# Kernel optimization log

Measured on AMD Instinct MI355X. Metric: run time of the kernel, lower is better.

## Reference

```python
"""Two-layer interleaved hybrid decoder trunk (causal).

Layer 0: sandwich-normed dilated sliding-window attention (LongNet mixture of
dilations, T5 relative bias) + sandwich-normed SwiGLU FFN.
Layer 1: sandwich-normed HGRN2 gated linear recurrence (chunkwise form) +
sandwich-normed SwiGLU FFN.

Inputs: x (BATCH, SEQ, D_MODEL) float32 plus learned parameters.
Output: (BATCH, SEQ, D_MODEL).
"""
import math
import jax, jax.numpy as jnp
from jax import lax

D_MODEL = 4096
BATCH = 2
SEQ = 8192
DEPTH = 2

N_MIXERS = 2
RMS_EPS = 1e-6

DILATED_GROUPS = ((128, 1), (512, 4), (2048, 16))
N_GROUPS = 3
ATTN_HEAD_DIM = 128
ATTN_HEADS_PER_GROUP = 16
ATTN_HEADS = N_GROUPS * ATTN_HEADS_PER_GROUP
ATTN_BLOCK = 128
NEG_INF = -1e30

NUM_BUCKETS = 32
MAX_EXACT = 16
REL_MAX_DISTANCE = 2048

HG_HEAD_DIM = 128
HG_HEADS = D_MODEL // HG_HEAD_DIM
HG_CHUNK = 64

D_FF = -(-8 * D_MODEL // (3 * 256)) * 256


def rms_norm(x, gain):
    xf = x.astype(jnp.float32)
    y = xf * lax.rsqrt(jnp.mean(xf * xf, axis=-1, keepdims=True) + RMS_EPS)
    return (y * gain.astype(jnp.float32)).astype(x.dtype)


def t5_causal_bucket(dist):
    dist = jnp.maximum(dist, 0)
    log_ratio = jnp.log(jnp.maximum(dist, 1).astype(jnp.float32) / MAX_EXACT) / math.log(REL_MAX_DISTANCE / MAX_EXACT)
    large = MAX_EXACT + (log_ratio * (NUM_BUCKETS - MAX_EXACT)).astype(jnp.int32)
    large = jnp.minimum(large, NUM_BUCKETS - 1)
    return jnp.where(dist < MAX_EXACT, dist, large)


def dilated_window_group(q, k, v, rel_bias_g, window, dilation):
    '''One head group: query t attends to t, t-d, t-2d, ... down to t-window.
    q, k, v: (B, S, H, Dh); rel_bias_g: (NUM_BUCKETS, H).
    Returns out (B, S, H, Dh) and log softmax denominator (B, S, H).'''
    B, S, H, Dh = q.shape
    span = window // dilation
    n = S // dilation
    nb = -(-n // ATTN_BLOCK)
    n_pad = nb * ATTN_BLOCK

    def to_blocks(a):
        a = a.reshape(B, n, dilation, H, Dh).transpose(0, 3, 2, 1, 4)
        a = jnp.pad(a, ((0, 0), (0, 0), (0, 0), (0, n_pad - n), (0, 0)))
        return a.reshape(B, H, dilation, nb, ATTN_BLOCK, Dh)

    def with_prev(a):
        prev = jnp.pad(a, ((0, 0), (0, 0), (0, 0), (1, 0), (0, 0), (0, 0)))[:, :, :, :-1]
        return jnp.concatenate([prev, a], axis=-2)

    qb = to_blocks(q)
    kc = with_prev(to_blocks(k))
    vc = with_prev(to_blocks(v))

    qi = jnp.arange(ATTN_BLOCK)[:, None]
    ki = jnp.arange(2 * ATTN_BLOCK)[None, :]
    rel = qi - ki + ATTN_BLOCK
    band = (rel >= 0) & (rel <= span)
    valid = band[None] & ((jnp.arange(nb)[:, None, None] > 0) | (ki[None] >= ATTN_BLOCK))
    bias = rel_bias_g[t5_causal_bucket(rel * dilation)].astype(jnp.float32)
    bias = bias.transpose(2, 0, 1)[None, :, None, None]

    logits = jnp.einsum('bhrnqd,bhrnkd->bhrnqk', qb, kc, preferred_element_type=jnp.float32) * (Dh ** -0.5) + bias
    logits = jnp.where(valid, logits, NEG_INF)
    lse = jax.nn.logsumexp(logits, axis=-1)
    probs = jnp.exp(logits - lse[..., None])
    out = jnp.einsum('bhrnqk,bhrnkd->bhrnqd', probs.astype(v.dtype), vc, preferred_element_type=jnp.float32)
    out = out.reshape(B, H, dilation, n_pad, Dh)[:, :, :, :n].transpose(0, 3, 2, 1, 4).reshape(B, S, H, Dh)
    lse = lse.reshape(B, H, dilation, n_pad)[..., :n].transpose(0, 3, 2, 1).reshape(B, S, H)
    return out, lse


def dilated_attention_mixer(y, w_in, w_out, rel_bias):
    B, S, _ = y.shape
    proj = (y @ w_in).reshape(B, S, N_GROUPS, 3, ATTN_HEADS_PER_GROUP, ATTN_HEAD_DIM)
    outs, lses = [], []
    for g, (window, dilation) in enumerate(DILATED_GROUPS):
        cols = rel_bias[:, g * ATTN_HEADS_PER_GROUP:(g + 1) * ATTN_HEADS_PER_GROUP]
        o, l = dilated_window_group(proj[:, :, g, 0], proj[:, :, g, 1], proj[:, :, g, 2], cols, window, dilation)
        outs.append(o)
        lses.append(l)
    alpha = jax.nn.softmax(jnp.stack(lses), axis=0)
    merged = jnp.sum(alpha[..., None] * jnp.stack(outs), axis=0)
    return merged.reshape(B, S, ATTN_HEADS_PER_GROUP * ATTN_HEAD_DIM).astype(y.dtype) @ w_out


def hgrn2_chunk_recurrence(q, k, v, log_f):
    '''S_t = diag(f_t) S_{t-1} + k_t^T v_t ; o_t = q_t S_t, chunkwise.
    q, k, log_f: (B,H,S,Dk) float32; v: (B,H,S,Dv) float32.'''
    B, H, S, Dk = q.shape
    Dv = v.shape[-1]
    nc = S // HG_CHUNK
    mid = HG_CHUNK // 2

    def chunks(a):
        return a.reshape(B, H, nc, HG_CHUNK, a.shape[-1]).transpose(2, 0, 1, 3, 4)

    causal = jnp.tril(jnp.ones((HG_CHUNK, HG_CHUNK), dtype=bool))

    def step(state, inp):
        qc, kc, vc, gc = inp
        b = jnp.cumsum(gc, axis=-2)
        b_ref = b[..., mid - 1:mid, :]
        b_last = b[..., -1:, :]
        inter = jnp.einsum('bhtd,bhde->bhte', qc * jnp.exp(b), state)
        scores = jnp.einsum('bhtd,bhsd->bhts', qc * jnp.exp(b - b_ref), kc * jnp.exp(b_ref - b))
        intra = jnp.einsum('bhts,bhse->bhte', jnp.where(causal, scores, 0.0), vc)
        new_state = state * jnp.exp(b_last[..., 0, :])[..., None] + jnp.einsum('bhsd,bhse->bhde', kc * jnp.exp(b_last - b), vc)
        return new_state, inter + intra

    state0 = jnp.zeros((B, H, Dk, Dv), jnp.float32)
    _, out = lax.scan(step, state0, (chunks(q), chunks(k), chunks(v), chunks(log_f)))
    return out.transpose(1, 2, 0, 3, 4).reshape(B, H, S, Dv)


def hgrn2_mixer(y, w_in, lower_bound, out_gain, w_out):
    B, S, _ = y.shape
    proj = (y @ w_in).reshape(B, S, 4, HG_HEADS, HG_HEAD_DIM).astype(jnp.float32)
    q_raw, f_raw, i_raw, g_raw = proj[:, :, 0], proj[:, :, 1], proj[:, :, 2], proj[:, :, 3]
    lb = lower_bound.astype(jnp.float32).reshape(HG_HEADS, HG_HEAD_DIM)
    forget = lb + (1.0 - lb) * jax.nn.sigmoid(f_raw)
    log_f = jnp.log(forget)
    key = 1.0 - forget
    q = jax.nn.silu(q_raw) * (HG_HEAD_DIM ** -0.5)
    to_bhsd = lambda a: a.transpose(0, 2, 1, 3)
    o = hgrn2_chunk_recurrence(to_bhsd(q), to_bhsd(key), to_bhsd(i_raw), to_bhsd(log_f))
    o = rms_norm(o, out_gain).transpose(0, 2, 1, 3) * jax.nn.silu(g_raw)
    return o.reshape(B, S, HG_HEADS * HG_HEAD_DIM).astype(y.dtype) @ w_out


def swiglu_ffn(y, w_in, w_out):
    h = y @ w_in
    gate, up = h[..., :D_FF], h[..., D_FF:]
    return (jax.nn.silu(gate) * up) @ w_out


def setup_inputs(seed: int = 0) -> dict:
    key = jax.random.key(seed)
    ks = jax.random.split(key, 11)
    n_attn = (DEPTH + 1) // 2
    n_hg = DEPTH // 2
    attn_in_cols = N_GROUPS * 3 * ATTN_HEADS_PER_GROUP * ATTN_HEAD_DIM
    attn_out_rows = ATTN_HEADS_PER_GROUP * ATTN_HEAD_DIM
    hg_width = HG_HEADS * HG_HEAD_DIM

    def dense(k, shape, fan_in):
        return jax.random.normal(k, shape, jnp.float32) * (fan_in ** -0.5)

    return {
        'x': jax.random.normal(ks[0], (BATCH, SEQ, D_MODEL), jnp.float32),
        'norm_gains': 1.0 + 0.05 * jax.random.normal(ks[1], (DEPTH, 4, D_MODEL), jnp.float32),
        'rel_bias': 0.1 * jax.random.normal(ks[2], (NUM_BUCKETS, ATTN_HEADS), jnp.float32),
        'attn_w_in': dense(ks[3], (n_attn, D_MODEL, attn_in_cols), D_MODEL),
        'attn_w_out': dense(ks[4], (n_attn, attn_out_rows, D_MODEL), attn_out_rows),
        'hgrn_w_in': dense(ks[5], (n_hg, D_MODEL, 4 * hg_width), D_MODEL),
        'hgrn_lb_logits': 1.0 + 0.1 * jax.random.normal(ks[6], (DEPTH, hg_width), jnp.float32),
        'hgrn_out_gain': 1.0 + 0.05 * jax.random.normal(ks[7], (n_hg, HG_HEAD_DIM), jnp.float32),
        'hgrn_w_out': dense(ks[8], (n_hg, hg_width, D_MODEL), hg_width),
        'ffn_w_in': dense(ks[9], (DEPTH, D_MODEL, 2 * D_FF), D_MODEL),
        'ffn_w_out': dense(ks[10], (DEPTH, D_FF, D_MODEL), D_FF),
    }


def reference(x, norm_gains, rel_bias, attn_w_in, attn_w_out, hgrn_w_in, hgrn_lb_logits,
              hgrn_out_gain, hgrn_w_out, ffn_w_in, ffn_w_out):
    lb_probs = jax.nn.softmax(hgrn_lb_logits.astype(jnp.float32), axis=0)
    lower_bounds = jnp.cumsum(lb_probs, axis=0) - lb_probs[0]
    h = x
    for i in range(DEPTH):
        gains = norm_gains[i]
        y = rms_norm(h, gains[0])
        if i % N_MIXERS == 0:
            y = dilated_attention_mixer(y, attn_w_in[i // N_MIXERS], attn_w_out[i // N_MIXERS], rel_bias)
        else:
            y = hgrn2_mixer(y, hgrn_w_in[i // N_MIXERS], lower_bounds[i], hgrn_out_gain[i // N_MIXERS], hgrn_w_out[i // N_MIXERS])
        h = h + rms_norm(y, gains[1])
        y = swiglu_ffn(rms_norm(h, gains[2]), ffn_w_in[i], ffn_w_out[i])
        h = h + rms_norm(y, gains[3])
    return h
```

## Files before the change

kernel.hip:

```cpp
#include <hip/hip_runtime.h>
#include <cstdio>
#include <cstdint>
#ifndef PG8_WGM
#define PG8_WGM 8
#endif
#ifndef MK_FFO_ROT
#define MK_FFO_ROT 1
#endif
namespace pg8 {
#define PG8_LAS __attribute__((address_space(3)))
typedef unsigned short bf16_t;
typedef short bf16x8 __attribute__((ext_vector_type(8)));
typedef float f32x4 __attribute__((ext_vector_type(4)));
typedef unsigned u32x4 __attribute__((ext_vector_type(4)));
constexpr int BM = 256, BK = 64, HALF = 128, HTB = HALF * BK * 2  , STAGE_BYTES = 8 * HTB, NXCD = 8, WGM = PG8_WGM;

__host__ __device__ __forceinline__ int lds_byte(int r, int c) { const int st = (r >> 4) * 2 + (c >> 5), rr = r & 15, cc = c & 31, ob = rr * 64 + cc * 2; return st * 1024 + (ob ^ (((ob >> 9) & 1) << 5)); }
__host__ __device__ __forceinline__ void stage_rc(int b, int& R, int& C) { const int st = b / 1024, sb = b % 1024, swz = sb ^ (((sb >> 9) & 1) << 5); R = (st >> 1) * 16 + swz / 64; C = (st & 1) * 32 + (swz % 64) / 2; }
__host__ __device__ __forceinline__ int perm32(int rho) { const int n = rho >> 4, i = rho & 15; return 8 * (i >> 2) + 4 * n + (i & 3); }

struct Unit { int pm, pn; };
struct Gemm { const bf16_t* A; const bf16_t* Bt; int M, N, K; };

struct StaticOrder {
// ... 33 lines not shown
#else
    *(u32x4*)p = v;
#endif
}
__device__ __forceinline__ void st16(void* p, u32x4 v) {
#if MK_ST_SC1
    asm volatile("global_store_dwordx4 %0, %1, off sc1\n\ts_nop 1" :: "v"(p), "v"(v) : "memory");
#else
    *(u32x4*)p = v;
#endif
}
__device__ __forceinline__ float silu_f(float x) { return x * __builtin_amdgcn_rcpf(1.0f + __expf(-x)); }
template <bool I8> struct EpiBf16T {
    static constexpr bool PERM = true, AFTER_DRAIN = false;
    bf16_t* O; int ldc; int split_cols; size_t split_stride; int dil; const float* sa; const float* sw;
    __device__ __forceinline__ void operator()(const typename AccT<I8>::type (&acc)[2][2][4][2], const Unit& u, int wr, int wc, int fr, int fq) const {
        const int row0 = u.pm * BM + wr * 64 + fr; int colt = u.pn * BM; bf16_t* base = O; int sh = 0;
        if (split_cols) { const int t = colt / split_cols; base += (size_t)t * split_stride; colt -= t * split_cols; if (dil) sh = 2 * (t / 3); }
        const int col0 = colt + wc * 32 + 8 * fq;
        f32x4 swv[2][2];
#pragma unroll
        for (int bj = 0; bj < 2; ++bj)
#pragma unroll
            for (int n = 0; n < 2; ++n) swv[bj][n] = I8 ? *(const f32x4*)(sw + u.pn * BM + wc * 32 + 8 * fq + bj * HALF + 4 * n) : (f32x4){1.f, 1.f, 1.f, 1.f};
#pragma unroll
        for (int ai = 0; ai < 2; ++ai)
#pragma unroll
            for (int m = 0; m < 4; ++m) { int r = row0 + ai * HALF + m * 16; const float sr = I8 ? sa[r] : 1.f;
                if (sh) { const int tt = r & 8191; r = (r & ~8191) + ((tt & ((1 << sh) - 1)) << (13 - sh)) + (tt >> sh); }
                bf16_t* rowp = base + (size_t)r * ldc + col0;
#pragma unroll
                for (int bj = 0; bj < 2; ++bj) { f32x4 v0, v1;
#pragma unroll
                    for (int j = 0; j < 4; ++j) { v0[j] = I8 ? (float)acc[ai][bj][m][0][j] * (sr * swv[bj][0][j]) : (float)acc[ai][bj][m][0][j]; v1[j] = I8 ? (float)acc[ai][bj][m][1][j] * (sr * swv[bj][1][j]) : (float)acc[ai][bj][m][1][j]; }
                    u32x4 w; w.x = cvt_pk_bf16(v0[0], v0[1]); w.y = cvt_pk_bf16(v0[2], v0[3]); w.z = cvt_pk_bf16(v1[0], v1[1]); w.w = cvt_pk_bf16(v1[2], v1[3]);
                    st16(rowp + bj * HALF, w); } }
    }
};
typedef EpiBf16T<false> EpiBf16;
struct EpiF32 {
    static constexpr bool PERM = false, AFTER_DRAIN = false;
    float* C; int ldc;
    __device__ __forceinline__ void operator()(const f32x4 (&acc)[2][2][4][2], const Unit& u, int wr, int wc, int fr, int fq) const {
        const int row0 = u.pm * BM + wr * 64 + fr, col0 = u.pn * BM + wc * 32 + 4 * fq;
#pragma unroll
        for (int ai = 0; ai < 2; ++ai)
#pragma unroll
            for (int m = 0; m < 4; ++m) { float* rowp = C + (size_t)(row0 + ai * HALF + m * 16) * ldc + col0;
#pragma unroll
                for (int bj = 0; bj < 2; ++bj)
#pragma unroll
// ... 222 lines not shown
    const int tid = threadIdx.x, wid = __builtin_amdgcn_readfirstlane(tid >> 6), lane = tid & 63, wr = wid >> 2, wc = wid & 3, fr = lane & 15, fq = lane >> 4;
    const int K = g.K, nt = K / BK;
    unsigned voffA[2], voffB[2];
#pragma unroll
    for (int i = 0; i < 2; ++i) { int R, C; stage_rc(tid * 16 + i * 8192, R, C); const int Rb = Epi::PERM ? ((R & ~31) + perm32(R & 31)) : R;
        voffA[i] = TM ? (unsigned)(tid * 16 + i * 8192) : (unsigned)(R * K + C) * 2u; voffB[i] = TM ? (unsigned)(tid * 16 + i * 8192) : (unsigned)(Rb * K + C) * 2u; }
    const size_t kstep = TM ? (size_t)32768 : (size_t)(BK * 2);
    const size_t hstep = TM ? (size_t)16384 : (size_t)HALF * K * 2;
    const size_t tstep = TM ? (size_t)nt * 32768 : 2 * hstep;
    const unsigned ldsw = (unsigned)wid * 1024u;
    const int aoff = lds_byte(wr * 64 + fr, fq * 8), boff = lds_byte(wc * 32 + fr, fq * 8);
#define PG8_SA(b, h) (((b) * 2 + (h)) * HTB)
#define PG8_SB(b, h) ((4 + (b) * 2 + (h)) * HTB)
#define PG8_STAGE(bufoff, gbase, voff) do { _Pragma("unroll") for (int _i = 0; _i < 2; ++_i) \
        __builtin_amdgcn_global_load_lds((const unsigned*)((const char*)(gbase) + (voff)[_i]), (PG8_LAS unsigned*)(lds + (bufoff) + ldsw + _i * 8192), 16, 0, 0); } while (0)
#define PG8_LDA(dst, b, h) do { _Pragma("unroll") for (int m = 0; m < 4; ++m) _Pragma("unroll") for (int k = 0; k < 2; ++k) dst[m][k] = *(const PG8_LAS bf16x8*)(lds + PG8_SA(b, h) + aoff + m * 2048 + k * 1024); } while (0)
#define PG8_LDB(dst, b, h) do { _Pragma("unroll") for (int n = 0; n < 2; ++n) _Pragma("unroll") for (int k = 0; k < 2; ++k) dst[n][k] = *(const PG8_LAS bf16x8*)(lds + PG8_SB(b, h) + boff + n * 2048 + k * 1024); } while (0)
#ifndef PG8_PRIO
#define PG8_PRIO 1
#endif
#define PG8_MMA(ai, bj, At, Bt) do { if (PG8_PRIO) __builtin_amdgcn_s_setprio(PG8_PRIO); _Pragma("unroll") for (int m = 0; m < 4; ++m) _Pragma("unroll") for (int n = 0; n < 2; ++n) _Pragma("unroll") for (int k = 0; k < 2; ++k) \
        acc[ai][bj][m][n] = mma16(Bt[n][k], At[m][k], acc[ai][bj][m][n]); if (PG8_PRIO) __builtin_amdgcn_s_setprio(0); } while (0)
#define PG8_WAIT_V(n) asm volatile("s_waitcnt vmcnt(" #n ")" ::: "memory")
#define PG8_WAIT_L(n) asm volatile("s_waitcnt lgkmcnt(" #n ")" ::: "memory")
#define PG8_BAR __builtin_amdgcn_s_barrier()
#define PG8_SCHED __builtin_amdgcn_sched_barrier(0)
#define PG8_TOUCH(uidx) do { if constexpr (TCH > 0) { Unit tu_; if (S.next((uidx), tu_)) { const char* tb_ = (const char*)g.Bt + (size_t)tu_.pn * tstep; const unsigned sh_ = (unsigned)cur.pm & 63u; \
        for (int l_ = tid; l_ < nt * 4; l_ += 512) { const size_t o_ = TM ? ((size_t)sh_ * (size_t)(nt * 512) + (size_t)l_ * 128) : ((size_t)(4 * sh_ + l_ / nt) * (size_t)(nt * 128) + (size_t)(l_ % nt) * 128); \
            __builtin_amdgcn_global_load_lds((const unsigned*)(tb_ + o_), (PG8_LAS unsigned*)(lds + STAGE_BYTES + wid * 256), 4, 0, 0); } } } } while (0)
    const unsigned ltoff = (lane < 8) ? (unsigned)(wid * 1024 + lane * 128) : (unsigned)(wid * 512 + (lane - 8) * 128);
// ... 6 lines not shown
    acc_t acc[2][2][4][2];
#pragma unroll
    for (int a = 0; a < 2; ++a)
#pragma unroll
        for (int b = 0; b < 2; ++b)
#pragma unroll
            for (int m = 0; m < 4; ++m)
#pragma unroll
                for (int n = 0; n < 2; ++n) acc[a][b][m][n] = AccT<I8>::zero();
    bf16x8 At[4][2], B0[2][2], B1[2][2];
    const char* cA = (const char*)g.A + (size_t)cur.pm * tstep; const char* cB = (const char*)g.Bt + (size_t)cur.pn * tstep;
    unsigned ltA = (unsigned)(cur.pn & 3) * 8192u, ltB = (unsigned)(cur.pm & 7) * 4096u;
    S.a_ready(cur);
    if constexpr (TCH > 0) { PG8_TOUCH(1); if constexpr (TCH > 1) PG8_TOUCH(2); }
    if constexpr (SP2) {
        PG8_STAGE(PG8_SB(0, 0), cB, voffB); PG8_STAGE(PG8_SB(0, 1), cB + hstep, voffB); PG8_STAGE(PG8_SA(0, 0), cA, voffA); PG8_STAGE(PG8_SA(0, 1), cA + hstep, voffA);
        if (wr == 1) PG8_BAR;
        PG8_WAIT_V(2); PG8_BAR;
        PG8_STAGE(PG8_SB(1, 0), cB + kstep, voffB); PG8_STAGE(PG8_SA(1, 0), cA + kstep, voffA); PG8_STAGE(PG8_SB(1, 1), cB + hstep + kstep, voffB);
        PG8_WAIT_V(6); PG8_BAR;
    } else {
        PG8_STAGE(PG8_SB(0, 0), cB, voffB); PG8_STAGE(PG8_SA(0, 0), cA, voffA); PG8_STAGE(PG8_SB(0, 1), cB + hstep, voffB); PG8_STAGE(PG8_SA(0, 1), cA + hstep, voffA);
        if (wr == 1) PG8_BAR;
        PG8_WAIT_V(4); PG8_BAR;
        PG8_STAGE(PG8_SB(1, 0), cB + kstep, voffB); PG8_STAGE(PG8_SA(1, 0), cA + kstep, voffA); PG8_STAGE(PG8_SB(1, 1), cB + hstep + kstep, voffB);
        PG8_WAIT_V(6); PG8_BAR;
    }
    for (;;) {
        const bool has_next = S.next(ui + 1, nxt);
        const char* nA = has_next ? (const char*)g.A + (size_t)nxt.pm * tstep : cA; const char* nB = has_next ? (const char*)g.Bt + (size_t)nxt.pn * tstep : cB;
        for (int krep = 0; krep < KREP; ++krep) {
        if (KREP > 1 && krep == KREP - 1 && krep > 0) {
_Pragma("unroll") for (int a = 0; a < 2; ++a) _Pragma("unroll") for (int b = 0; b < 2; ++b) _Pragma("unroll") for (int m = 0; m < 4; ++m) _Pragma("unroll") for (int n = 0; n < 2; ++n) acc[a][b][m][n] = AccT<I8>::zero(); }
        const char* nA2 = (krep == KREP - 1) ? nA : cA; const char* nB2 = (krep == KREP - 1) ? nB : cB;
        for (int t = 0; t < nt; t += 2) {
            const bool last = (t == nt - 2);
            const char* a1 = cA + (size_t)(t + 1) * kstep;
            const char* a2 = last ? nA2 : cA + (size_t)(t + 2) * kstep; const char* b2 = last ? nB2 : cB + (size_t)(t + 2) * kstep;
            const char* a3 = a2 + kstep; const char* b3 = b2 + kstep;
            const char *ta0 = cA, *tb0 = cB, *ta1 = cA, *tb1 = cB;
            if constexpr (LT > 0) { const int q0 = t + LT, q1 = t + 1 + LT;
                if (q0 < nt) { ta0 = cA + (size_t)q0 * kstep; tb0 = cB + (size_t)q0 * kstep; } else if (krep == KREP - 1 && has_next && q0 - nt < nt) { ta0 = nA + (size_t)(q0 - nt) * kstep; tb0 = nB + (size_t)(q0 - nt) * kstep; }
                if (q1 < nt) { ta1 = cA + (size_t)q1 * kstep; tb1 = cB + (size_t)q1 * kstep; } else if (krep == KREP - 1 && has_next && q1 - nt < nt) { ta1 = nA + (size_t)(q1 - nt) * kstep; tb1 = nB + (size_t)(q1 - nt) * kstep; } }
            if (last && has_next && krep == KREP - 1) S.a_ready(nxt);
            if constexpr (SP2) {
            PG8_LDB(B0, 0, 0); PG8_LDB(B1, 0, 1); PG8_SCHED; PG8_LDA(At, 0, 0); PG8_STAGE(PG8_SA(1, 1), a1 + hstep, voffA);
            PG8_WAIT_VS(); PG8_WAIT_L(0); PG8_BAR; PG8_MMA(0, 0, At, B0); PG8_MMA(0, 1, At, B1); PG8_BAR; PG8_SCHED;
            PG8_LDA(At, 0, 1); PG8_LTOUCH(ta0, tb0); PG8_STAGE(PG8_SB(0, 0), b2, voffB); PG8_STAGE(PG8_SB(0, 1), b2 + hstep, voffB); PG8_STAGE(PG8_SA(0, 0), a2, voffA);
            PG8_WAIT_VS(); PG8_WAIT_L(0); PG8_BAR; PG8_MMA(1, 0, At, B0); PG8_MMA(1, 1, At, B1); PG8_BAR; PG8_SCHED;
            PG8_LDB(B0, 1, 0); PG8_LDB(B1, 1, 1); PG8_SCHED; PG8_LDA(At, 1, 0); PG8_STAGE(PG8_SA(0, 1), a2 + hstep, voffA);
            PG8_WAIT_VS(); PG8_WAIT_L(0); PG8_BAR; PG8_MMA(0, 0, At, B0); PG8_MMA(0, 1, At, B1); PG8_BAR; PG8_SCHED;
            PG8_LDA(At, 1, 1); PG8_LTOUCH(ta1, tb1); PG8_STAGE(PG8_SB(1, 0), b3, voffB); PG8_STAGE(PG8_SB(1, 1), b3 + hstep, voffB); PG8_STAGE(PG8_SA(1, 0), a3, voffA);
            PG8_WAIT_VS(); PG8_WAIT_L(0); PG8_BAR; PG8_MMA(1, 0, At, B0); PG8_MMA(1, 1, At, B1); PG8_BAR; PG8_SCHED;
            } else {
            PG8_LDB(B0, 0, 0); PG8_SCHED; PG8_LDA(At, 0, 0); PG8_STAGE(PG8_SA(1, 1), a1 + hstep, voffA);
            PG8_WAIT_L(8); PG8_BAR; PG8_WAIT_L(0); PG8_MMA(0, 0, At, B0); PG8_BAR; PG8_SCHED;
            PG8_LDB(B1, 0, 1); PG8_STAGE(PG8_SB(0, 0), b2, voffB);
            PG8_BAR; PG8_WAIT_L(0); PG8_MMA(0, 1, At, B1); PG8_BAR;
            PG8_LDA(At, 0, 1); PG8_STAGE(PG8_SA(0, 0), a2, voffA);
            PG8_BAR; PG8_WAIT_L(0); PG8_MMA(1, 0, At, B0); PG8_BAR; PG8_SCHED;
            PG8_STAGE(PG8_SB(0, 1), b2 + hstep, voffB);
            PG8_WAIT_V(6); PG8_BAR; PG8_MMA(1, 1, At, B1); PG8_BAR;
            PG8_LDB(B0, 1, 0); PG8_SCHED; PG8_LDA(At, 1, 0); PG8_STAGE(PG8_SA(0, 1), a2 + hstep, voffA);
            PG8_WAIT_L(8); PG8_BAR; PG8_WAIT_L(0); PG8_MMA(0, 0, At, B0); PG8_BAR; PG8_SCHED;
            PG8_LDB(B1, 1, 1); PG8_STAGE(PG8_SB(1, 0), b3, voffB);
            PG8_BAR; PG8_WAIT_L(0); PG8_MMA(0, 1, At, B1); PG8_BAR;
            PG8_LDA(At, 1, 1); PG8_STAGE(PG8_SA(1, 0), a3, voffA);
            PG8_BAR; PG8_WAIT_L(0); PG8_MMA(1, 0, At, B0); PG8_BAR; PG8_SCHED;
            PG8_STAGE(PG8_SB(1, 1), b3 + hstep, voffB);
            PG8_WAIT_V(6); PG8_BAR; PG8_MMA(1, 1, At, B1); PG8_BAR;
            }
        }
        }
        if constexpr (ALIGN_EPI) { if (wr == 0) PG8_BAR; }
        if constexpr (!Epi::AFTER_DRAIN) { E(acc, cur, wr, wc, fr, fq); if constexpr (EREP > 1) { asm volatile("" ::: "memory"); E.alt()(acc, cur, wr, wc, fr, fq); } S.done(cur); PG8_TOUCH(ui + 1 + TCH); }
        if (!has_next) break;
#pragma unroll
        for (int a = 0; a < 2; ++a)
#pragma unroll
            for (int b = 0; b < 2; ++b)
#pragma unroll
                for (int m = 0; m < 4; ++m)
#pragma unroll
                    for (int n = 0; n < 2; ++n) acc[a][b][m][n] = AccT<I8>::zero();
// ... 111 lines not shown
#define MK_REP_BAR 0
#endif
constexpr int REP_BAR = MK_REP_BAR;
#ifndef MK_NT_W
#define MK_NT_W 0
#endif
#if MK_NT_W
#define MK_LD_W(p) __builtin_nontemporal_load(p)
#else
#define MK_LD_W(p) (*(p))
#endif
#ifndef MK_P0_OVL
#define MK_P0_OVL 0
#endif
constexpr bool P0_OVL = MK_P0_OVL;
#ifndef MK_P0_STRIP
#define MK_P0_STRIP 1
#endif
constexpr bool P0_STRIP = MK_P0_STRIP;
#ifndef MK_HGO_I8
#define MK_HGO_I8 1
#endif
constexpr bool HGO_I8 = MK_HGO_I8;
constexpr int NPH = 16;
constexpr int N_LAUNCHES = MK_N_LAUNCHES;
static_assert(N_LAUNCHES == 1 || N_LAUNCHES == NPH, "MK_N_LAUNCHES is 1 or NPH");

constexpr int BATCH = 2, SEQ = 8192, DM = 4096, M = BATCH * SEQ, DFF = 11008, NQKV = 18432, NHG = 16384, DATT = 2048, HD = 128;
constexpr float RMS_EPS = 1e-6f;
constexpr float QSCALE = 0.08838834764831845f;
// ... 532 lines not shown
            float ss = (o.x * o.x + o.y * o.y) + (o.z * o.z + o.w * o.w);
#pragma unroll
            for (int k = 1; k < 32; k <<= 1) ss += __shfl_xor(ss, k);
            const float rstd = 1.f / sqrtf(ss * (1.f / HD) + RMS_EPS);
            const float g0 = bflo(gw2.x), g1 = bfhi(gw2.x), g2 = bflo(gw2.y), g3 = bfhi(gw2.y);
            v2u w; w.x = pk2(o.x * rstd * gn.x * (g0 / (1.f + __expf(-g0))), o.y * rstd * gn.y * (g1 / (1.f + __expf(-g1))));
            w.y = pk2(o.z * rstd * gn.z * (g2 / (1.f + __expf(-g2))), o.w * rstd * gn.w * (g3 / (1.f + __expf(-g3))));
            o8[64 * j] = w;
        }
    }
}
typedef short v4i16_t __attribute__((ext_vector_type(4)));
constexpr int AT_K = 0, AT_KP = 128 * 272, AT_V = 2 * AT_KP, AT_VP = 128 * 288, AT_BT = AT_V + 2 * AT_VP, AT_END = AT_BT + 1024;
static_assert(AT_END <= LDSCTL_OFF, "attention LDS map");
constexpr size_t WS_AO = 2334 * MiB, WS_LSE = 2526 * MiB, WS_END2 = 2529 * MiB;
__device__ __forceinline__ void attn_load_page(LAS unsigned char* L, int tid, const bf16* Kt, const bf16* Vt, int row0, int h, int slot) {
#pragma unroll
    for (int i = 0; i < 4; ++i) { const int chunk = tid + 512 * i, r = chunk >> 4, c = chunk & 15;
        const v4u kv = *(const GAS v4u*)(Kt + (size_t)(row0 + r) * 2048 + h * 128 + 8 * c); const v4u vv = *(const GAS v4u*)(Vt + (size_t)(row0 + r) * 2048 + h * 128 + 8 * c);
        *(LAS v4u*)(L + AT_K + slot * AT_KP + r * 272 + 16 * c) = kv; *(LAS v4u*)(L + AT_V + slot * AT_VP + r * 288 + 16 * c) = vv; }
}
__device__ __forceinline__ void attn_mfma(Frame& F) {
    const bf16* QKVp = (const bf16*)(F.ws + WS_QKV); bf16* AO = (bf16*)(F.ws + WS_AO); float* LSE = (float*)(F.ws + WS_LSE); const float* BT = (const float*)(F.ws + WS_TAB);
    LAS unsigned char* L = F.lds;
    const int w = F.wave, li = F.lane & 15, g4 = F.lane >> 4;
    const int per = (6144 + F.G - 1) / F.G, U0 = F.vcu * per, U1 = (U0 + per) < 6144 ? (U0 + per) : 6144;
    int prevU = -2;
    v4u pk[4], pv[4];
#define AT_DECODE(UU, gh_, qb_, g_, h_, q0_) const int gh_ = (UU) >> 7, qb_ = (UU) & 127, g_ = gh_ >> 4, h_ = gh_ & 15, q0_ = 128 * qb_
#define AT_PREFETCH(UU) do { AT_DECODE(UU, ghn, qbn, gn_, hn, q0n); (void)qbn; const bf16* Kn = QKVp + (size_t)(3 * gn_ + 1) * M * 2048; const bf16* Vn = Kn + (size_t)M * 2048; \
        _Pragma("unroll") for (int i = 0; i < 4; ++i) { const int chunk = F.tid + 512 * i, r = chunk >> 4, c = chunk & 15; \
            pk[i] = *(const GAS v4u*)(Kn + (size_t)(q0n + r) * 2048 + hn * 128 + 8 * c); pv[i] = *(const GAS v4u*)(Vn + (size_t)(q0n + r) * 2048 + hn * 128 + 8 * c); } \
        } while (0)
    if (U0 < U1) AT_PREFETCH(U0);
#pragma unroll 1
    for (int U = U0; U < U1; ++U) {
        const int gh = U >> 7, qb = U & 127, g = gh >> 4, h = gh & 15, sh = 2 * g, n = SEQ >> sh, q0 = 128 * qb, i0 = q0 & (n - 1);
        const bool first = (i0 == 0);
        const bf16* Qt = QKVp + (size_t)(3 * g) * M * 2048; const bf16* Kt = Qt + (size_t)M * 2048; const bf16* Vt = Kt + (size_t)M * 2048;
        __builtin_amdgcn_s_barrier(); asm volatile("" ::: "memory");
        if (U == U0 || qb == 0) { if (F.tid < 161) { const int rel = F.tid - 16; ((LAS float*)(L + AT_BT))[F.tid] = (rel >= 0 && rel <= 128) ? BT[gh * 129 + rel] : 0.f; } }
        if (first) { for (int i = F.tid; i < AT_VP / 16; i += NWAVES * 64) *(LAS v4u*)(L + AT_V + ((qb - 1) & 1) * AT_VP + 16 * i) = (v4u){0u, 0u, 0u, 0u}; }
        else if (prevU != U - 1) attn_load_page(L, F.tid, Kt, Vt, q0 - 128, h, (qb - 1) & 1);
#pragma unroll
        for (int i = 0; i < 4; ++i) { const int chunk = F.tid + 512 * i, r = chunk >> 4, c = chunk & 15;
            *(LAS v4u*)(L + AT_K + (qb & 1) * AT_KP + r * 272 + 16 * c) = pk[i]; *(LAS v4u*)(L + AT_V + (qb & 1) * AT_VP + r * 288 + 16 * c) = pv[i]; }
        prevU = U;
        bf16x8 qf[4];
        { const bf16* qp = Qt + (size_t)(q0 + 16 * w + li) * 2048 + h * 128 + 8 * g4;
#pragma unroll
          for (int ds = 0; ds < 4; ++ds) qf[ds] = *(const GAS bf16x8*)(qp + 32 * ds); }
        LDS_WAIT(); __builtin_amdgcn_s_barrier(); asm volatile("" ::: "memory");
        { const int Un = (U + 1 < U1) ? U + 1 : U; AT_PREFETCH(Un); }
        f32x4 sc[9];
        __builtin_amdgcn_s_setprio(1);
#pragma unroll
        for (int blk = 0; blk < 9; ++blk) { const int kb = w + blk, slot = (qb - 1 + (kb >> 3)) & 1;
            const LAS unsigned char* kp = L + AT_K + slot * AT_KP + ((kb & 7) * 16 + li) * 272 + 16 * g4;
            f32x4 acc = (f32x4){0.f, 0.f, 0.f, 0.f};
#pragma unroll
            for (int ds = 0; ds < 4; ++ds) { const bf16x8 a = *(const LAS bf16x8*)(kp + 64 * ds); acc = __builtin_amdgcn_mfma_f32_16x16x32_bf16(a, qf[ds], acc, 0, 0, 0); }
            sc[blk] = acc; }
        __builtin_amdgcn_s_setprio(0);
        const LAS float* bt = (const LAS float*)(L + AT_BT) + (16 + 128 + li - 4 * g4);
        const int ql = 16 * w + li, relmax = first ? (ql < 128 ? ql : 128) : 128;
        float mx = -INFINITY;
#pragma unroll
        for (int blk = 0; blk < 9; ++blk)
#pragma unroll
            for (int r = 0; r < 4; ++r) { const int rel = 128 + li - 16 * blk - 4 * g4 - r; const float bias = bt[-(16 * blk + r)];
                const float s = (rel >= 0 && rel <= relmax) ? sc[blk][r] * QSCALE + bias : -INFINITY; sc[blk][r] = s; mx = fmaxf(mx, s); }
        mx = fmaxf(mx, __shfl_xor(mx, 16)); mx = fmaxf(mx, __shfl_xor(mx, 32));
        float lsum = 0.f;
#pragma unroll
        for (int blk = 0; blk < 9; ++blk)
#pragma unroll
            for (int r = 0; r < 4; ++r) { const float p = __expf(sc[blk][r] - mx); sc[blk][r] = p; lsum += p; }
        lsum += __shfl_xor(lsum, 16); lsum += __shfl_xor(lsum, 32);
        f32x4 o[8];
#pragma unroll
        for (int db = 0; db < 8; ++db) o[db] = (f32x4){0.f, 0.f, 0.f, 0.f};
        __builtin_amdgcn_s_setprio(1);
#pragma unroll
        for (int st = 0; st < 5; ++st) {
            const int ba = 2 * st, bb = (2 * st + 1) < 9 ? (2 * st + 1) : 8;
            v4u pw; pw.x = cvtpk(sc[ba][0], sc[ba][1]); pw.y = cvtpk(sc[ba][2], sc[ba][3]);
// ... 5 lines not shown
#pragma unroll
            for (int db = 0; db < 8; ++db) {
                const v4i16_t lo = __builtin_amdgcn_ds_read_tr16_b64_v4i16((LAS v4i16_t*)(va + 32 * db)), hi = __builtin_amdgcn_ds_read_tr16_b64_v4i16((LAS v4i16_t*)(vb + 32 * db));
                const bf16x8 a = __builtin_shufflevector(lo, hi, 0, 1, 2, 3, 4, 5, 6, 7);
                o[db] = __builtin_amdgcn_mfma_f32_16x16x32_bf16(a, pf, o[db], 0, 0, 0); }
        }
        __builtin_amdgcn_s_setprio(0);
        const float inv = 1.f / lsum;
        const size_t orow = (size_t)g * M + (size_t)(q0 + 16 * w + li);
        bf16* op = AO + orow * 2048 + h * 128 + 4 * g4;
#pragma unroll
        for (int db = 0; db < 8; ++db) *(GAS v2u*)(op + 16 * db) = (v2u){cvtpk(o[db][0] * inv, o[db][1] * inv), cvtpk(o[db][2] * inv, o[db][3] * inv)};
        if (g4 == 0) LSE[orow * 16 + h] = mx + __logf(lsum);
    }
#undef AT_PREFETCH
#undef AT_DECODE
}
__device__ __forceinline__ void attn_merge(Frame& F) {
    const int gw = F.vcu * NWAVES + F.wave, NGW = F.G * NWAVES;
    const bf16* AO = (const bf16*)(F.ws + WS_AO); const float* LSE = (const float*)(F.ws + WS_LSE); bf16* MRG = (bf16*)(F.ws + WS_MRG);
    for (int m = gw; m < M; m += NGW) {
        const int t = m & (SEQ - 1), bbase = m & ~(SEQ - 1);
        size_t rows[3];
#pragma unroll
        for (int g = 0; g < 3; ++g) { const int sh = 2 * g; rows[g] = (size_t)g * M + (size_t)(bbase + ((t & ((1 << sh) - 1)) << (13 - sh)) + (t >> sh)); }
#pragma unroll
        for (int k = 0; k < 4; ++k) {
            const int hd = (F.lane >> 4) + 4 * k, c = F.lane + 64 * k;
            const float l0 = LSE[rows[0] * 16 + hd], l1 = LSE[rows[1] * 16 + hd], l2 = LSE[rows[2] * 16 + hd];
            const float mx = fmaxf(l0, fmaxf(l1, l2)); float w0 = __expf(l0 - mx), w1 = __expf(l1 - mx), w2 = __expf(l2 - mx); const float inv = 1.f / (w0 + w1 + w2); w0 *= inv; w1 *= inv; w2 *= inv;
// ... 407 lines not shown
#define IN(k) (lo <= (k) && (k) < hi)
#define BOTH(k) (IN(k) && IN((k) + 1))
    bf16* const XN = (bf16*)(ws + WS_XN); bf16* const HB = (bf16*)(ws + WS_HB); bf16* const Y = (bf16*)(ws + WS_Y); bf16* const ACT = (bf16*)(ws + WS_ACT);

    if (IN(0)) { for (int rep_ = 0; rep_ < REP_P0; ++rep_) p0_prologue(F);
        if (FFN_I8 && !P0_STRIP) { GRID_BAR(18);
            for (int l = 0; l < 2; ++l) p0_quant_rows<TM_FFI>(F, (const bf16*)(ws + WS_WFFI + l * WFFI_STRIDE), ws + WS_W8 + l * W8_STRIDE, (float*)(ws + WS_SW) + l * 2 * DFF, 2 * DFF);
            if (HGO_I8) p0_quant_wout<DM>(F, (const bf16*)(ws + WS_WHGO), ws + WS_W8G, (float*)(ws + WS_SWG));
            if (FFO_I8) for (int l = 0; l < 2; ++l) p0_quant_wout<DFF>(F, (const bf16*)(ws + WS_WFFO + l * WFFO_STRIDE), ws + WS_W8O + l * W8O_STRIDE, (float*)(ws + WS_SWO) + l * DM);
            if (ATT_I8) p0_quant_rows<false>(F, (const bf16*)(ws + WS_WATTI), ws + WS_W8A, (float*)(ws + WS_SWA), NQKV);
            if (HG_I8) p0_quant_rows<false>(F, (const bf16*)(ws + WS_WHGI), ws + WS_W8H, (float*)(ws + WS_SWH), NHG); }
        if (BOTH(0)) GRID_BAR(0); }
    if (IN(1)) {
        pg8::StaticOrder S; S.init(M, NQKV, F.G, (int)blockIdx.x);
        pg8::Gemm g{XN, ATT_I8 ? (const bf16*)(ws + WS_W8A) : (const bf16*)(ws + WS_WATTI), M, NQKV, ATT_I8 ? DM / 2 : DM};
        pg8::EpiBf16T<ATT_I8> E{(bf16*)(ws + WS_QKV), ATTN_MFMA ? 2048 : NQKV, ATTN_MFMA ? 2048 : 0, ATTN_MFMA ? (size_t)M * 2048 : 0, ATTN_MFMA ? 1 : 0, (const float*)(ws + WS_SA), (const float*)(ws + WS_SWA)};
        const bool ovl_first = ((int)blockIdx.x & 1) == 0;
        if (P0_STRIP && P0_OVL && ovl_first) run_strips<4>(F, F.vcu, F.G);
        pg8::gemm_phase<pg8::EpiBf16T<ATT_I8>, pg8::StaticOrder, PG8_ALIGN, PG8_SP2, ATT_I8>(F.lds + RING_OFF, g, S, E); if (REP_GEMM > 1) { pg8::gemm_phase<pg8::EpiBf16T<ATT_I8>, pg8::StaticOrder, PG8_ALIGN, PG8_SP2, ATT_I8>(F.lds + RING_OFF, g, S, E); }
        if (P0_STRIP && P0_OVL && !ovl_first) { asm volatile("s_waitcnt vmcnt(0)" ::: "memory"); __syncthreads(); run_strips<4>(F, F.vcu, F.G); }
        if (BOTH(1)) GRID_BAR(1);
    }
    if (IN(2)) { if (ATTN_MFMA) { for (int rep_ = 0; rep_ < REP_ATT; ++rep_) { attn_mfma(F); GRID_BAR(16); attn_merge(F); if (rep_ + 1 < REP_ATT) GRID_BAR(17); } } else attn_naive(F); if (BOTH(2)) GRID_BAR(2); }
    if (IN(3)) {
        pg8::Gemm g{(const bf16*)(ws + WS_MRG), (const bf16*)(ws + WS_WATTO), M, DM, DATT}; pg8::StaticOrder S; S.init(M, DM, F.G, (int)blockIdx.x);
        pg8::EpiBf16 E{Y, DM, 0, 0, 0, nullptr, nullptr};
        pg8::gemm_phase<pg8::EpiBf16, pg8::StaticOrder, PG8_ALIGN, PG8_SP2>(F.lds + RING_OFF, g, S, E); if (REP_GEMM > 1) { pg8::gemm_phase<pg8::EpiBf16, pg8::StaticOrder, PG8_ALIGN, PG8_SP2>(F.lds + RING_OFF, g, S, E); }
        if (BOTH(3)) GRID_BAR(3);
    }
    if (IN(4)) { for (int rep_ = 0; rep_ < REP_NORM; ++rep_) norm_rows<true, FFN_I8 ? (TM_FFI ? 3 : 2) : 1, false, true>(F, F.x, Y, HB, XN, F.gains + 1 * DM, F.gains + 2 * DM, (float*)(ws + WS_SA)); if (BOTH(4)) GRID_BAR(4); }
    if (IN(5)) {
// ... 132 lines not shown
```

Before: 8.729 ms.

## Store QKV head-major and prefetch next query fragment in attention

The QKV projection epilogue now writes each 128-wide head as its own contiguous (M,128) plane, so the attention kernel's K/V page loads and Q loads read contiguous rows instead of rows strided by 2048 elements. The attention loop also issues the next unit's query fragment load early, overlapping it with the softmax work, and applies the bias in a separate pass before masking. A nontemporal option for B-operand staging loads is added but left off by default. The head-major layout changes addressing in both the producer GEMM epilogue and the consumer attention code, and every other reader of QKV has to agree with it.

```diff
diff --git a/kernel.hip b/kernel.hip
--- a/kernel.hip
+++ b/kernel.hip
@@ -71,6 +71,7 @@
 template <bool I8> struct EpiBf16T {
     static constexpr bool PERM = true, AFTER_DRAIN = false;
     bf16_t* O; int ldc; int split_cols; size_t split_stride; int dil; const float* sa; const float* sw;
+    size_t hm = 0;
     __device__ __forceinline__ void operator()(const typename AccT<I8>::type (&acc)[2][2][4][2], const Unit& u, int wr, int wc, int fr, int fq) const {
         const int row0 = u.pm * BM + wr * 64 + fr; int colt = u.pn * BM; bf16_t* base = O; int sh = 0;
         if (split_cols) { const int t = colt / split_cols; base += (size_t)t * split_stride; colt -= t * split_cols; if (dil) sh = 2 * (t / 3); }
@@ -85,13 +86,13 @@
 #pragma unroll
             for (int m = 0; m < 4; ++m) { int r = row0 + ai * HALF + m * 16; const float sr = I8 ? sa[r] : 1.f;
                 if (sh) { const int tt = r & 8191; r = (r & ~8191) + ((tt & ((1 << sh) - 1)) << (13 - sh)) + (tt >> sh); }
-                bf16_t* rowp = base + (size_t)r * ldc + col0;
+                bf16_t* rowp = hm ? base + (size_t)(colt >> 7) * hm + (size_t)r * 128 + (col0 & 127) : base + (size_t)r * ldc + col0;
 #pragma unroll
                 for (int bj = 0; bj < 2; ++bj) { f32x4 v0, v1;
 #pragma unroll
                     for (int j = 0; j < 4; ++j) { v0[j] = I8 ? (float)acc[ai][bj][m][0][j] * (sr * swv[bj][0][j]) : (float)acc[ai][bj][m][0][j]; v1[j] = I8 ? (float)acc[ai][bj][m][1][j] * (sr * swv[bj][1][j]) : (float)acc[ai][bj][m][1][j]; }
                     u32x4 w; w.x = cvt_pk_bf16(v0[0], v0[1]); w.y = cvt_pk_bf16(v0[2], v0[3]); w.z = cvt_pk_bf16(v1[0], v1[1]); w.w = cvt_pk_bf16(v1[2], v1[3]);
-                    st16(rowp + bj * HALF, w); } }
+                    st16(rowp + (hm ? (size_t)bj * hm : (size_t)(bj * HALF)), w); } }
     }
 };
 typedef EpiBf16T<false> EpiBf16;
@@ -344,6 +345,11 @@
 #define PG8_SB(b, h) ((4 + (b) * 2 + (h)) * HTB)
 #define PG8_STAGE(bufoff, gbase, voff) do { _Pragma("unroll") for (int _i = 0; _i < 2; ++_i) \
         __builtin_amdgcn_global_load_lds((const unsigned*)((const char*)(gbase) + (voff)[_i]), (PG8_LAS unsigned*)(lds + (bufoff) + ldsw + _i * 8192), 16, 0, 0); } while (0)
+#ifndef MK_B_NT
+#define MK_B_NT 0
+#endif
+#define PG8_STAGEB(bufoff, gbase, voff) do { _Pragma("unroll") for (int _i = 0; _i < 2; ++_i) \
+        __builtin_amdgcn_global_load_lds((const unsigned*)((const char*)(gbase) + (voff)[_i]), (PG8_LAS unsigned*)(lds + (bufoff) + ldsw + _i * 8192), 16, 0, MK_B_NT ? 2 : 0); } while (0)
 #define PG8_LDA(dst, b, h) do { _Pragma("unroll") for (int m = 0; m < 4; ++m) _Pragma("unroll") for (int k = 0; k < 2; ++k) dst[m][k] = *(const PG8_LAS bf16x8*)(lds + PG8_SA(b, h) + aoff + m * 2048 + k * 1024); } while (0)
 #define PG8_LDB(dst, b, h) do { _Pragma("unroll") for (int n = 0; n < 2; ++n) _Pragma("unroll") for (int k = 0; k < 2; ++k) dst[n][k] = *(const PG8_LAS bf16x8*)(lds + PG8_SB(b, h) + boff + n * 2048 + k * 1024); } while (0)
 #ifndef PG8_PRIO
@@ -380,16 +386,16 @@
     S.a_ready(cur);
     if constexpr (TCH > 0) { PG8_TOUCH(1); if constexpr (TCH > 1) PG8_TOUCH(2); }
     if constexpr (SP2) {
-        PG8_STAGE(PG8_SB(0, 0), cB, voffB); PG8_STAGE(PG8_SB(0, 1), cB + hstep, voffB); PG8_STAGE(PG8_SA(0, 0), cA, voffA); PG8_STAGE(PG8_SA(0, 1), cA + hstep, voffA);
+        PG8_STAGEB(PG8_SB(0, 0), cB, voffB); PG8_STAGEB(PG8_SB(0, 1), cB + hstep, voffB); PG8_STAGE(PG8_SA(0, 0), cA, voffA); PG8_STAGE(PG8_SA(0, 1), cA + hstep, voffA);
         if (wr == 1) PG8_BAR;
         PG8_WAIT_V(2); PG8_BAR;
-        PG8_STAGE(PG8_SB(1, 0), cB + kstep, voffB); PG8_STAGE(PG8_SA(1, 0), cA + kstep, voffA); PG8_STAGE(PG8_SB(1, 1), cB + hstep + kstep, voffB);
+        PG8_STAGEB(PG8_SB(1, 0), cB + kstep, voffB); PG8_STAGE(PG8_SA(1, 0), cA + kstep, voffA); PG8_STAGEB(PG8_SB(1, 1), cB + hstep + kstep, voffB);
         PG8_WAIT_V(6); PG8_BAR;
     } else {
-        PG8_STAGE(PG8_SB(0, 0), cB, voffB); PG8_STAGE(PG8_SA(0, 0), cA, voffA); PG8_STAGE(PG8_SB(0, 1), cB + hstep, voffB); PG8_STAGE(PG8_SA(0, 1), cA + hstep, voffA);
+        PG8_STAGEB(PG8_SB(0, 0), cB, voffB); PG8_STAGE(PG8_SA(0, 0), cA, voffA); PG8_STAGEB(PG8_SB(0, 1), cB + hstep, voffB); PG8_STAGE(PG8_SA(0, 1), cA + hstep, voffA);
         if (wr == 1) PG8_BAR;
         PG8_WAIT_V(4); PG8_BAR;
-        PG8_STAGE(PG8_SB(1, 0), cB + kstep, voffB); PG8_STAGE(PG8_SA(1, 0), cA + kstep, voffA); PG8_STAGE(PG8_SB(1, 1), cB + hstep + kstep, voffB);
+        PG8_STAGEB(PG8_SB(1, 0), cB + kstep, voffB); PG8_STAGE(PG8_SA(1, 0), cA + kstep, voffA); PG8_STAGEB(PG8_SB(1, 1), cB + hstep + kstep, voffB);
         PG8_WAIT_V(6); PG8_BAR;
     }
     for (;;) {
@@ -412,28 +418,28 @@
             if constexpr (SP2) {
             PG8_LDB(B0, 0, 0); PG8_LDB(B1, 0, 1); PG8_SCHED; PG8_LDA(At, 0, 0); PG8_STAGE(PG8_SA(1, 1), a1 + hstep, voffA);
             PG8_WAIT_VS(); PG8_WAIT_L(0); PG8_BAR; PG8_MMA(0, 0, At, B0); PG8_MMA(0, 1, At, B1); PG8_BAR; PG8_SCHED;
-            PG8_LDA(At, 0, 1); PG8_LTOUCH(ta0, tb0); PG8_STAGE(PG8_SB(0, 0), b2, voffB); PG8_STAGE(PG8_SB(0, 1), b2 + hstep, voffB); PG8_STAGE(PG8_SA(0, 0), a2, voffA);
+            PG8_LDA(At, 0, 1); PG8_LTOUCH(ta0, tb0); PG8_STAGEB(PG8_SB(0, 0), b2, voffB); PG8_STAGEB(PG8_SB(0, 1), b2 + hstep, voffB); PG8_STAGE(PG8_SA(0, 0), a2, voffA);
             PG8_WAIT_VS(); PG8_WAIT_L(0); PG8_BAR; PG8_MMA(1, 0, At, B0); PG8_MMA(1, 1, At, B1); PG8_BAR; PG8_SCHED;
             PG8_LDB(B0, 1, 0); PG8_LDB(B1, 1, 1); PG8_SCHED; PG8_LDA(At, 1, 0); PG8_STAGE(PG8_SA(0, 1), a2 + hstep, voffA);
             PG8_WAIT_VS(); PG8_WAIT_L(0); PG8_BAR; PG8_MMA(0, 0, At, B0); PG8_MMA(0, 1, At, B1); PG8_BAR; PG8_SCHED;
-            PG8_LDA(At, 1, 1); PG8_LTOUCH(ta1, tb1); PG8_STAGE(PG8_SB(1, 0), b3, voffB); PG8_STAGE(PG8_SB(1, 1), b3 + hstep, voffB); PG8_STAGE(PG8_SA(1, 0), a3, voffA);
+            PG8_LDA(At, 1, 1); PG8_LTOUCH(ta1, tb1); PG8_STAGEB(PG8_SB(1, 0), b3, voffB); PG8_STAGEB(PG8_SB(1, 1), b3 + hstep, voffB); PG8_STAGE(PG8_SA(1, 0), a3, voffA);
             PG8_WAIT_VS(); PG8_WAIT_L(0); PG8_BAR; PG8_MMA(1, 0, At, B0); PG8_MMA(1, 1, At, B1); PG8_BAR; PG8_SCHED;
             } else {
             PG8_LDB(B0, 0, 0); PG8_SCHED; PG8_LDA(At, 0, 0); PG8_STAGE(PG8_SA(1, 1), a1 + hstep, voffA);
             PG8_WAIT_L(8); PG8_BAR; PG8_WAIT_L(0); PG8_MMA(0, 0, At, B0); PG8_BAR; PG8_SCHED;
-            PG8_LDB(B1, 0, 1); PG8_STAGE(PG8_SB(0, 0), b2, voffB);
+            PG8_LDB(B1, 0, 1); PG8_STAGEB(PG8_SB(0, 0), b2, voffB);
             PG8_BAR; PG8_WAIT_L(0); PG8_MMA(0, 1, At, B1); PG8_BAR;
             PG8_LDA(At, 0, 1); PG8_STAGE(PG8_SA(0, 0), a2, voffA);
             PG8_BAR; PG8_WAIT_L(0); PG8_MMA(1, 0, At, B0); PG8_BAR; PG8_SCHED;
-            PG8_STAGE(PG8_SB(0, 1), b2 + hstep, voffB);
+            PG8_STAGEB(PG8_SB(0, 1), b2 + hstep, voffB);
             PG8_WAIT_V(6); PG8_BAR; PG8_MMA(1, 1, At, B1); PG8_BAR;
             PG8_LDB(B0, 1, 0); PG8_SCHED; PG8_LDA(At, 1, 0); PG8_STAGE(PG8_SA(0, 1), a2 + hstep, voffA);
             PG8_WAIT_L(8); PG8_BAR; PG8_WAIT_L(0); PG8_MMA(0, 0, At, B0); PG8_BAR; PG8_SCHED;
-            PG8_LDB(B1, 1, 1); PG8_STAGE(PG8_SB(1, 0), b3, voffB);
+            PG8_LDB(B1, 1, 1); PG8_STAGEB(PG8_SB(1, 0), b3, voffB);
             PG8_BAR; PG8_WAIT_L(0); PG8_MMA(0, 1, At, B1); PG8_BAR;
             PG8_LDA(At, 1, 1); PG8_STAGE(PG8_SA(1, 0), a3, voffA);
             PG8_BAR; PG8_WAIT_L(0); PG8_MMA(1, 0, At, B0); PG8_BAR; PG8_SCHED;
-            PG8_STAGE(PG8_SB(1, 1), b3 + hstep, voffB);
+            PG8_STAGEB(PG8_SB(1, 1), b3 + hstep, voffB);
             PG8_WAIT_V(6); PG8_BAR; PG8_MMA(1, 1, At, B1); PG8_BAR;
             }
         }
@@ -575,6 +581,10 @@
 #define MK_P0_OVL 0
 #endif
 constexpr bool P0_OVL = MK_P0_OVL;
+#ifndef MK_QKV_HM
+#define MK_QKV_HM 1
+#endif
+constexpr bool QKV_HM = MK_QKV_HM;
 #ifndef MK_P0_STRIP
 #define MK_P0_STRIP 1
 #endif
@@ -1137,10 +1147,11 @@
 constexpr int AT_K = 0, AT_KP = 128 * 272, AT_V = 2 * AT_KP, AT_VP = 128 * 288, AT_BT = AT_V + 2 * AT_VP, AT_END = AT_BT + 1024;
 static_assert(AT_END <= LDSCTL_OFF, "attention LDS map");
 constexpr size_t WS_AO = 2334 * MiB, WS_LSE = 2526 * MiB, WS_END2 = 2529 * MiB;
+#define AT_ROW(row_, h_) (QKV_HM ? (size_t)(h_) * ((size_t)M * 128) + (size_t)(row_) * 128 : (size_t)(row_) * 2048 + (size_t)(h_) * 128)
 __device__ __forceinline__ void attn_load_page(LAS unsigned char* L, int tid, const bf16* Kt, const bf16* Vt, int row0, int h, int slot) {
 #pragma unroll
     for (int i = 0; i < 4; ++i) { const int chunk = tid + 512 * i, r = chunk >> 4, c = chunk & 15;
-        const v4u kv = *(const GAS v4u*)(Kt + (size_t)(row0 + r) * 2048 + h * 128 + 8 * c); const v4u vv = *(const GAS v4u*)(Vt + (size_t)(row0 + r) * 2048 + h * 128 + 8 * c);
+        const v4u kv = *(const GAS v4u*)(Kt + AT_ROW(row0 + r, h) + 8 * c); const v4u vv = *(const GAS v4u*)(Vt + AT_ROW(row0 + r, h) + 8 * c);
         *(LAS v4u*)(L + AT_K + slot * AT_KP + r * 272 + 16 * c) = kv; *(LAS v4u*)(L + AT_V + slot * AT_VP + r * 288 + 16 * c) = vv; }
 }
 __device__ __forceinline__ void attn_mfma(Frame& F) {
@@ -1153,9 +1164,12 @@
 #define AT_DECODE(UU, gh_, qb_, g_, h_, q0_) const int gh_ = (UU) >> 7, qb_ = (UU) & 127, g_ = gh_ >> 4, h_ = gh_ & 15, q0_ = 128 * qb_
 #define AT_PREFETCH(UU) do { AT_DECODE(UU, ghn, qbn, gn_, hn, q0n); (void)qbn; const bf16* Kn = QKVp + (size_t)(3 * gn_ + 1) * M * 2048; const bf16* Vn = Kn + (size_t)M * 2048; \
         _Pragma("unroll") for (int i = 0; i < 4; ++i) { const int chunk = F.tid + 512 * i, r = chunk >> 4, c = chunk & 15; \
-            pk[i] = *(const GAS v4u*)(Kn + (size_t)(q0n + r) * 2048 + hn * 128 + 8 * c); pv[i] = *(const GAS v4u*)(Vn + (size_t)(q0n + r) * 2048 + hn * 128 + 8 * c); } \
+            pk[i] = *(const GAS v4u*)(Kn + AT_ROW(q0n + r, hn) + 8 * c); pv[i] = *(const GAS v4u*)(Vn + AT_ROW(q0n + r, hn) + 8 * c); } \
         } while (0)
-    if (U0 < U1) AT_PREFETCH(U0);
+#define AT_QLOAD(UU) do { AT_DECODE(UU, ghq, qbq, gq_, hq, q0q); (void)qbq; const bf16* qp = QKVp + (size_t)(3 * gq_) * M * 2048 + AT_ROW(q0q + 16 * w + li, hq) + 8 * g4; \
+        _Pragma("unroll") for (int ds = 0; ds < 4; ++ds) qf[ds] = *(const GAS bf16x8*)(qp + 32 * ds); } while (0)
+    bf16x8 qf[4];
+    if (U0 < U1) { AT_PREFETCH(U0); AT_QLOAD(U0); }
 #pragma unroll 1
     for (int U = U0; U < U1; ++U) {
         const int gh = U >> 7, qb = U & 127, g = gh >> 4, h = gh & 15, sh = 2 * g, n = SEQ >> sh, q0 = 128 * qb, i0 = q0 & (n - 1);
@@ -1169,10 +1183,6 @@
         for (int i = 0; i < 4; ++i) { const int chunk = F.tid + 512 * i, r = chunk >> 4, c = chunk & 15;
             *(LAS v4u*)(L + AT_K + (qb & 1) * AT_KP + r * 272 + 16 * c) = pk[i]; *(LAS v4u*)(L + AT_V + (qb & 1) * AT_VP + r * 288 + 16 * c) = pv[i]; }
         prevU = U;
-        bf16x8 qf[4];
-        { const bf16* qp = Qt + (size_t)(q0 + 16 * w + li) * 2048 + h * 128 + 8 * g4;
-#pragma unroll
-          for (int ds = 0; ds < 4; ++ds) qf[ds] = *(const GAS bf16x8*)(qp + 32 * ds); }
         LDS_WAIT(); __builtin_amdgcn_s_barrier(); asm volatile("" ::: "memory");
         { const int Un = (U + 1 < U1) ? U + 1 : U; AT_PREFETCH(Un); }
         f32x4 sc[9];
@@ -1185,14 +1195,19 @@
             for (int ds = 0; ds < 4; ++ds) { const bf16x8 a = *(const LAS bf16x8*)(kp + 64 * ds); acc = __builtin_amdgcn_mfma_f32_16x16x32_bf16(a, qf[ds], acc, 0, 0, 0); }
             sc[blk] = acc; }
         __builtin_amdgcn_s_setprio(0);
+        { const int Uq = (U + 1 < U1) ? U + 1 : U; AT_QLOAD(Uq); }
         const LAS float* bt = (const LAS float*)(L + AT_BT) + (16 + 128 + li - 4 * g4);
         const int ql = 16 * w + li, relmax = first ? (ql < 128 ? ql : 128) : 128;
         float mx = -INFINITY;
 #pragma unroll
         for (int blk = 0; blk < 9; ++blk)
 #pragma unroll
-            for (int r = 0; r < 4; ++r) { const int rel = 128 + li - 16 * blk - 4 * g4 - r; const float bias = bt[-(16 * blk + r)];
-                const float s = (rel >= 0 && rel <= relmax) ? sc[blk][r] * QSCALE + bias : -INFINITY; sc[blk][r] = s; mx = fmaxf(mx, s); }
+            for (int r = 0; r < 4; ++r) sc[blk][r] = sc[blk][r] * QSCALE + *(const volatile LAS float*)(bt - (16 * blk + r));
+#pragma unroll
+        for (int blk = 0; blk < 9; ++blk)
+#pragma unroll
+            for (int r = 0; r < 4; ++r) { const int rel = 128 + li - 16 * blk - 4 * g4 - r;
+                const float s = (rel >= 0 && rel <= relmax) ? sc[blk][r] : -INFINITY; sc[blk][r] = s; mx = fmaxf(mx, s); }
         mx = fmaxf(mx, __shfl_xor(mx, 16)); mx = fmaxf(mx, __shfl_xor(mx, 32));
         float lsum = 0.f;
 #pragma unroll
@@ -1228,6 +1243,7 @@
         if (g4 == 0) LSE[orow * 16 + h] = mx + __logf(lsum);
     }
 #undef AT_PREFETCH
+#undef AT_QLOAD
 #undef AT_DECODE
 }
 __device__ __forceinline__ void attn_merge(Frame& F) {
@@ -1665,7 +1681,7 @@
     if (IN(1)) {
         pg8::StaticOrder S; S.init(M, NQKV, F.G, (int)blockIdx.x);
         pg8::Gemm g{XN, ATT_I8 ? (const bf16*)(ws + WS_W8A) : (const bf16*)(ws + WS_WATTI), M, NQKV, ATT_I8 ? DM / 2 : DM};
-        pg8::EpiBf16T<ATT_I8> E{(bf16*)(ws + WS_QKV), ATTN_MFMA ? 2048 : NQKV, ATTN_MFMA ? 2048 : 0, ATTN_MFMA ? (size_t)M * 2048 : 0, ATTN_MFMA ? 1 : 0, (const float*)(ws + WS_SA), (const float*)(ws + WS_SWA)};
+        pg8::EpiBf16T<ATT_I8> E{(bf16*)(ws + WS_QKV), ATTN_MFMA ? 2048 : NQKV, ATTN_MFMA ? 2048 : 0, ATTN_MFMA ? (size_t)M * 2048 : 0, ATTN_MFMA ? 1 : 0, (const float*)(ws + WS_SA), (const float*)(ws + WS_SWA), (ATTN_MFMA && QKV_HM) ? (size_t)M * 128 : (size_t)0};
         const bool ovl_first = ((int)blockIdx.x & 1) == 0;
         if (P0_STRIP && P0_OVL && ovl_first) run_strips<4>(F, F.vcu, F.G);
         pg8::gemm_phase<pg8::EpiBf16T<ATT_I8>, pg8::StaticOrder, PG8_ALIGN, PG8_SP2, ATT_I8>(F.lds + RING_OFF, g, S, E); if (REP_GEMM > 1) { pg8::gemm_phase<pg8::EpiBf16T<ATT_I8>, pg8::StaticOrder, PG8_ALIGN, PG8_SP2, ATT_I8>(F.lds + RING_OFF, g, S, E); }
```

Measured after the change: 8.698 ms, median of 2. Within noise of the previous version (-0.4%).
